# Performance work log

Hardware: AMD Instinct MI355X
Metric: run time of the kernel (lower is better)

Reference implementation:

```python
import jax
import jax.numpy as jnp
from jax import lax
import numpy as np

D_MODEL = 1024
BATCH = 32
SEQ = 2048
DEPTH = 4

GRID_W = 64
N_MIXERS = 3
HEAD_DIM = 64
D_FF = 4 * D_MODEL
D_PLE = 256
NA_HEADS = D_MODEL // HEAD_DIM
NA_KH_MAX = 8
NA_KW = 16
GQA_HEADS = D_MODEL // HEAD_DIM
GQA_KV_HEADS = GQA_HEADS // 4
GQA_GROUP = GQA_HEADS // GQA_KV_HEADS
Q_BLOCK = 128
ROPE_THETA = 10000.0
ML_HEADS = 8
ML_DV = D_MODEL // ML_HEADS
ML_DQK = ML_DV // 2
ML_CHUNK = 64
N_A = (DEPTH + N_MIXERS - 1) // N_MIXERS
N_B = (DEPTH + N_MIXERS - 2) // N_MIXERS
N_C = DEPTH // N_MIXERS
DN_ALPHA = (2 * DEPTH) ** 0.25
DN_BETA = (8 * DEPTH) ** -0.25
EPS = 1e-6


def layer_norm(x, g, b):
    xf = x.astype(jnp.float32)
    mu = jnp.mean(xf, -1, keepdims=True)
    var = jnp.mean(jnp.square(xf - mu), -1, keepdims=True)
    return ((xf - mu) * lax.rsqrt(var + EPS) * g.astype(jnp.float32) + b.astype(jnp.float32)).astype(x.dtype)


def rms_norm(x, g):
    xf = x.astype(jnp.float32)
    return xf * lax.rsqrt(jnp.mean(jnp.square(xf), -1, keepdims=True) + EPS) * g.astype(jnp.float32)


def neighborhood_attention(x, w_qkv, rpb, w_o):
    bsz, seq, _ = x.shape
    rows = seq // GRID_W
    kh = min(NA_KH_MAX, rows)
    qkv = (x @ w_qkv).reshape(bsz, rows, GRID_W, 3, NA_HEADS, HEAD_DIM)
    q = qkv[:, :, :, 0] * HEAD_DIM ** -0.5
    k = qkv[:, :, :, 1]
    v = qkv[:, :, :, 2]
    col = np.arange(GRID_W)
    c0 = np.clip(col - NA_KW // 2, 0, GRID_W - NA_KW)
    col_in = (col[None, :] >= c0[:, None]) & (col[None, :] < c0[:, None] + NA_KW)
    dc = np.clip(col[None, :] - col[:, None], 1 - NA_KW, NA_KW - 1) + NA_KW - 1

    def row_block(r):
        r0 = jnp.clip(r - kh // 2, 0, rows - kh)
        q_r = lax.dynamic_index_in_dim(q, r, axis=1, keepdims=False)
        k_b = lax.dynamic_slice_in_dim(k, r0, kh, axis=1)
        v_b = lax.dynamic_slice_in_dim(v, r0, kh, axis=1)
        s = jnp.einsum('bqhd,bakhd->bhqak', q_r, k_b, preferred_element_type=jnp.float32)
        dr = r0 + jnp.arange(kh) - r + NA_KH_MAX - 1
        bias = rpb[:, dr[None, :, None], dc[:, None, :]].astype(jnp.float32)
        s = jnp.where(col_in[:, None, :], s + bias, -jnp.inf)
        pr = jax.nn.softmax(s, axis=(-2, -1))
        return jnp.einsum('bhqak,bakhd->bqhd', pr.astype(v.dtype), v_b)

    out = lax.map(row_block, jnp.arange(rows))
    return jnp.moveaxis(out, 0, 1).reshape(bsz, seq, D_MODEL) @ w_o


def axial_rope_tables(seq):
    t = jnp.arange(seq)
    row = (t // GRID_W).astype(jnp.float32)
    col = (t % GRID_W).astype(jnp.float32)
    n_pairs = HEAD_DIM // 4
    inv = ROPE_THETA ** (-jnp.arange(n_pairs, dtype=jnp.float32) / n_pairs)
    ang = jnp.concatenate([row[:, None] * inv, col[:, None] * inv], -1)
    return jnp.cos(ang), jnp.sin(ang)


def apply_rope(x, cos, sin):
    shape = (x.shape[1],) + (1,) * (x.ndim - 3) + (cos.shape[-1],)
    c = cos.reshape(shape)
    s = sin.reshape(shape)
    x0, x1 = x[..., 0::2], x[..., 1::2]
    return jnp.stack([x0 * c - x1 * s, x0 * s + x1 * c], -1).reshape(x.shape)


def gqa_axial(x, w_qkv, q_norm, k_norm, w_o):
    bsz, seq, _ = x.shape
    kvd = GQA_KV_HEADS * HEAD_DIM
    qkv = x @ w_qkv
    q = qkv[..., :D_MODEL].reshape(bsz, seq, GQA_KV_HEADS, GQA_GROUP, HEAD_DIM)
    k = qkv[..., D_MODEL:D_MODEL + kvd].reshape(bsz, seq, GQA_KV_HEADS, HEAD_DIM)
    v = qkv[..., D_MODEL + kvd:].reshape(bsz, seq, GQA_KV_HEADS, HEAD_DIM)
    cos, sin = axial_rope_tables(seq)
    q = (apply_rope(rms_norm(q, q_norm), cos, sin) * HEAD_DIM ** -0.5).astype(x.dtype)
    k = apply_rope(rms_norm(k, k_norm), cos, sin).astype(x.dtype)
    n_blk = seq // Q_BLOCK
    qb = jnp.moveaxis(q.reshape(bsz, n_blk, Q_BLOCK, GQA_KV_HEADS, GQA_GROUP, HEAD_DIM), 1, 0)

    def block(q_blk):
        s = jnp.einsum('bqkgd,bskd->bkgqs', q_blk, k, preferred_element_type=jnp.float32)
        pr = jax.nn.softmax(s, axis=-1)
        return jnp.einsum('bkgqs,bskd->bqkgd', pr.astype(v.dtype), v)

    out = lax.map(block, qb)
    return jnp.moveaxis(out, 0, 1).reshape(bsz, seq, D_MODEL) @ w_o


def mlstm_scan(q, k, v, log_i, log_f):
    bsz, nh, seq, dqk = q.shape
    dv = v.shape[-1]
    nc, L = seq // ML_CHUNK, ML_CHUNK
    qc, kc, vc = [jnp.moveaxis(a.reshape(bsz, nh, nc, L, a.shape[-1]), 2, 0) for a in (q, k, v)]
    ic, fc = [jnp.moveaxis(a.reshape(bsz, nh, nc, L), 2, 0) for a in (log_i, log_f)]
    tri = jnp.tril(jnp.ones((L, L), bool))

    def step(carry, xs):
        C, n, m = carry
        q_, k_, v_, li, lf = xs
        b = jnp.cumsum(lf, axis=-1)
        d = jnp.where(tri, b[..., :, None] - b[..., None, :] + li[..., None, :], -jnp.inf)
        inter = b + m[..., None]
        m_t = jnp.maximum(jnp.max(d, -1), inter)
        w = jnp.exp(d - m_t[..., None])
        s_inter = jnp.exp(inter - m_t)
        qk = jnp.einsum('bhtd,bhsd->bhts', q_, k_) * w
        num = s_inter[..., None] * jnp.einsum('bhtd,bhdv->bhtv', q_, C) + jnp.einsum('bhts,bhsv->bhtv', qk, v_)
        den = s_inter * jnp.einsum('bhtd,bhd->bht', q_, n) + jnp.sum(qk, -1)
        h = num / jnp.maximum(jnp.abs(den), jnp.exp(-m_t))[..., None]
        b_last = b[..., -1]
        g = b_last[..., None] - b + li
        m_new = jnp.maximum(b_last + m, jnp.max(g, -1))
        decay = jnp.exp(b_last + m - m_new)
        wk = jnp.exp(g - m_new[..., None])[..., None] * k_
        C_new = decay[..., None, None] * C + jnp.einsum('bhsd,bhsv->bhdv', wk, v_)
        n_new = decay[..., None] * n + jnp.sum(wk, -2)
        return (C_new, n_new, m_new), h

    init = (jnp.zeros((bsz, nh, dqk, dv), jnp.float32), jnp.zeros((bsz, nh, dqk), jnp.float32),
            jnp.zeros((bsz, nh), jnp.float32))
    _, h = lax.scan(step, init, (qc, kc, vc, ic, fc))
    return jnp.moveaxis(h, 0, 2).reshape(bsz, nh, seq, dv)


def mlstm_mixer(x, w_in, b_gates, norm_g, w_o):
    bsz, seq, _ = x.shape
    qk_w = ML_HEADS * ML_DQK
    z = x @ w_in

    def heads(a, dh):
        return a.reshape(bsz, seq, ML_HEADS, dh).transpose(0, 2, 1, 3).astype(jnp.float32)

    q = heads(z[..., :qk_w], ML_DQK) * ML_DQK ** -0.5
    k = heads(z[..., qk_w:2 * qk_w], ML_DQK)
    v = heads(z[..., 2 * qk_w:2 * qk_w + D_MODEL], ML_DV)
    o = jax.nn.sigmoid(z[..., 2 * qk_w + D_MODEL:2 * qk_w + 2 * D_MODEL].astype(jnp.float32))
    gates = (z[..., 2 * qk_w + 2 * D_MODEL:].astype(jnp.float32) + b_gates.astype(jnp.float32))
    gates = gates.reshape(bsz, seq, 4, ML_HEADS).transpose(2, 0, 3, 1)
    i_fw, f_fw, i_bw, f_bw = gates[0], gates[1], gates[2], gates[3]
    h_fw = mlstm_scan(q, k, v, i_fw, jax.nn.log_sigmoid(f_fw))
    flip = lambda a: jnp.flip(a, axis=2)
    h_bw = flip(mlstm_scan(flip(q), flip(k), flip(v), flip(i_bw), flip(jax.nn.log_sigmoid(f_bw))))
    h = (h_fw + h_bw).transpose(0, 2, 1, 3)
    h = rms_norm(h, norm_g.reshape(ML_HEADS, ML_DV)).reshape(bsz, seq, D_MODEL)
    return (o * h).astype(x.dtype) @ w_o


def setup_inputs(seed: int = 0) -> dict:
    key = jax.random.key(seed)
    ks = jax.random.split(key, 24)
    f32 = jnp.float32

    def dense(k, shape, scale=1.0):
        return jax.random.normal(k, shape, f32) * (shape[-2] ** -0.5) * scale

    def gain(k, shape):
        return 1.0 + 0.02 * jax.random.normal(k, shape, f32)

    def small(k, shape):
        return 0.02 * jax.random.normal(k, shape, f32)

    x = jax.random.normal(ks[0], (BATCH, SEQ, D_MODEL), f32)
    p = jax.random.normal(ks[1], (DEPTH, BATCH, SEQ, D_PLE), f32)
    na_scale = jnp.concatenate([jnp.ones((2 * D_MODEL,), f32), jnp.full((D_MODEL,), DN_BETA, f32)])
    na_w_qkv = dense(ks[2], (N_A, D_MODEL, 3 * D_MODEL)) * na_scale
    na_rpb = small(ks[3], (N_A, NA_HEADS, 2 * NA_KH_MAX - 1, 2 * NA_KW - 1))
    na_w_o = dense(ks[4], (N_A, D_MODEL, D_MODEL), DN_BETA)
    kvd = GQA_KV_HEADS * HEAD_DIM
    gq_scale = jnp.concatenate([jnp.ones((D_MODEL + kvd,), f32), jnp.full((kvd,), DN_BETA, f32)])
    gq_w_qkv = dense(ks[5], (N_B, D_MODEL, D_MODEL + 2 * kvd)) * gq_scale
    gq_q_norm = gain(ks[6], (N_B, HEAD_DIM))
    gq_k_norm = gain(ks[7], (N_B, HEAD_DIM))
    gq_w_o = dense(ks[8], (N_B, D_MODEL, D_MODEL), DN_BETA)
    ml_cols = 2 * ML_HEADS * ML_DQK + 2 * D_MODEL + 4 * ML_HEADS
    ml_w_in = dense(ks[9], (N_C, D_MODEL, ml_cols))
    f_bias = jnp.linspace(3.0, 6.0, ML_HEADS, dtype=f32)
    zero_b = jnp.zeros((ML_HEADS,), f32)
    ml_b_gates = (0.1 * jax.random.normal(ks[10], (N_C, 4, ML_HEADS), f32)
                  + jnp.stack([zero_b, f_bias, zero_b, f_bias])).reshape(N_C, 4 * ML_HEADS)
    ml_norm_g = gain(ks[11], (N_C, D_MODEL))
    ml_w_o = dense(ks[12], (N_C, D_MODEL, D_MODEL), DN_BETA)
    ln1_g = gain(ks[13], (DEPTH, D_MODEL))
    ln1_b = small(ks[14], (DEPTH, D_MODEL))
    w_ff1 = dense(ks[15], (DEPTH, D_MODEL, D_FF))
    w_ff2 = dense(ks[16], (DEPTH, D_FF, D_MODEL), DN_BETA)
    ln2_g = gain(ks[17], (DEPTH, D_MODEL))
    ln2_b = small(ks[18], (DEPTH, D_MODEL))
    w_ple_gate = dense(ks[19], (DEPTH, D_MODEL, D_MODEL))
    w_ple_proj = dense(ks[20], (DEPTH, D_PLE, D_MODEL), DN_BETA)
    return {'x': x, 'p': p, 'na_w_qkv': na_w_qkv, 'na_rpb': na_rpb, 'na_w_o': na_w_o,
            'gq_w_qkv': gq_w_qkv, 'gq_q_norm': gq_q_norm, 'gq_k_norm': gq_k_norm, 'gq_w_o': gq_w_o,
            'ml_w_in': ml_w_in, 'ml_b_gates': ml_b_gates, 'ml_norm_g': ml_norm_g, 'ml_w_o': ml_w_o,
            'ln1_g': ln1_g, 'ln1_b': ln1_b, 'w_ff1': w_ff1, 'w_ff2': w_ff2, 'ln2_g': ln2_g, 'ln2_b': ln2_b,
            'w_ple_gate': w_ple_gate, 'w_ple_proj': w_ple_proj}


def reference(x, p, na_w_qkv, na_rpb, na_w_o, gq_w_qkv, gq_q_norm, gq_k_norm, gq_w_o,
              ml_w_in, ml_b_gates, ml_norm_g, ml_w_o, ln1_g, ln1_b, w_ff1, w_ff2, ln2_g, ln2_b,
              w_ple_gate, w_ple_proj):
    for i in range(DEPTH):
        kind, j = i % N_MIXERS, i // N_MIXERS
        if kind == 0:
            mix = neighborhood_attention(x, na_w_qkv[j], na_rpb[j], na_w_o[j])
        elif kind == 1:
            mix = gqa_axial(x, gq_w_qkv[j], gq_q_norm[j], gq_k_norm[j], gq_w_o[j])
        else:
            mix = mlstm_mixer(x, ml_w_in[j], ml_b_gates[j], ml_norm_g[j], ml_w_o[j])
        x = layer_norm(DN_ALPHA * x + mix, ln1_g[i], ln1_b[i])
        hid = jnp.square(jax.nn.relu(x @ w_ff1[i]))
        ple = jax.nn.sigmoid(x @ w_ple_gate[i]) * (p[i] @ w_ple_proj[i])
        x = layer_norm(DN_ALPHA * x + hid @ w_ff2[i] + ple, ln2_g[i], ln2_b[i])
    return x
```

## Files before the change

kernel.hip:

```cpp
#include <hip/hip_runtime.h>
#include <hip/hip_cooperative_groups.h>
#include <cstdio>
#include <cstdint>
namespace cg = cooperative_groups;
namespace pg8 {
#define PG8_LAS __attribute__((address_space(3)))
typedef unsigned short bf16_t;
typedef short bf16x8 __attribute__((ext_vector_type(8)));
typedef float f32x4 __attribute__((ext_vector_type(4)));
typedef unsigned u32x4 __attribute__((ext_vector_type(4)));
constexpr int BM = 256, BK = 64, HALF = 128, HTB = HALF * BK * 2  , STAGE_BYTES = 8 * HTB, NXCD = 8, WGM = 8;

__host__ __device__ __forceinline__ int lds_byte(int r, int c) { const int st = (r >> 4) * 2 + (c >> 5), rr = r & 15, cc = c & 31, ob = rr * 64 + cc * 2; return st * 1024 + (ob ^ (((ob >> 9) & 1) << 5)); }
__host__ __device__ __forceinline__ void stage_rc(int b, int& R, int& C) { const int st = b / 1024, sb = b % 1024, swz = sb ^ (((sb >> 9) & 1) << 5); R = (st >> 1) * 16 + swz / 64; C = (st & 1) * 32 + (swz % 64) / 2; }
__host__ __device__ __forceinline__ int perm32(int rho) { const int n = rho >> 4, i = rho & 15; return 8 * (i >> 2) + 4 * n + (i & 3); }

struct Unit { int pm, pn; };
struct Gemm { const bf16_t* A; const bf16_t* Bt; int M, N, K; };

struct StaticOrder {
    int nM, nN, nwg, G, c;
    __host__ __device__ void init(int M, int N, int G_, int c_) { nM = M / BM; nN = N / BM; nwg = nM * nN; G = G_; c = c_; }
    __host__ __device__ bool next(int i, Unit& u) const {
        const long L = (long)i * G + c; if (L >= nwg) return false;
// ... 401 lines not shown
    STEP(pB0,pB1,pA0,pA1,t,true,true,true);     WAIT_BAR(2); RESC(); ROT();
    STEP(pA0,pA1,pB0,pB1,t+1,true,true,true);   WAIT_BAR(2); RESC(); ROT();
  }
  #undef CMASK
  #define CMASK(P0,P1,t) do{}while(0)
  #define ENDW(tt) do{ if((tt)+3<NT){WAIT_BAR(2);} else if((tt)+2<NT){WAIT_BAR(1);} else {WAIT_BAR(0);} }while(0)
  for(;t+1<NT;t+=2){
    STEP(pB0,pB1,pA0,pA1,t,(t+3<NT),(t+1<NT),(t+1<NT));       ENDW(t);   RESC(); ROT();
    STEP(pA0,pA1,pB0,pB1,t+1,(t+4<NT),(t+2<NT),(t+2<NT));     ENDW(t+1); RESC(); ROT();
  }
  STEP(pB0,pB1,pA0,pA1,NT-1,false,false,false); RESC();
  { float sacc=pB0[0]+pB0[1]; _Pragma("unroll") for(int r=2;r<16;++r)sacc+=pB0[r]; _Pragma("unroll") for(int r=0;r<16;++r)sacc+=pB1[r]; l_reg+=sacc;
    pw0=(u32x4){PKW(pB0,0),PKW(pB0,2),PKW(pB0,4),PKW(pB0,6)};pw1=(u32x4){PKW(pB0,8),PKW(pB0,10),PKW(pB0,12),PKW(pB0,14)};pw2=(u32x4){PKW(pB1,0),PKW(pB1,2),PKW(pB1,4),PKW(pB1,6)};pw3=(u32x4){PKW(pB1,8),PKW(pB1,10),PKW(pB1,12),PKW(pB1,14)};
    SBAR(); pv(o,vb0+sl_cur,PAF(0),PAF(1),PAF(2),PAF(3)); }
  #undef PKW
  #undef PAF
  #undef VFR
  #undef PIN
  #undef MX3
  #undef GAPA
  #undef GAPB
  #undef EX
  #undef VRD
  #undef KRD
  #undef STEP
  #undef ENDW
  {auto rr=__builtin_amdgcn_permlane32_swap(__float_as_uint(l_reg),__float_as_uint(l_reg),false,false);l_reg=__uint_as_float(rr[0])+__uint_as_float(rr[1]);}
  if(hi==0)wsf[32+r32]=l_reg;asm volatile("s_waitcnt lgkmcnt(0)":::"memory");
  float rli[16];
  #pragma unroll
  for(int r=0;r<16;++r)rli[r]=__builtin_amdgcn_rcpf(wsf[32+crow(r,hi)]);
  bf16*Ow=O+(rowbase+q0+wid*QBLK)*OP+h*D;
  { bf16*stg=(bf16*)(shm+LDS_OST)+wid*2048;
    #pragma unroll
    for(int r=0;r<16;++r){const int orow=crow(r,hi);
      #pragma unroll
      for(int d0=0;d0<2;++d0)stg[orow*64+d0*32+r32]=__float2bfloat16(o[d0][r]*rli[r]);}
    asm volatile("s_waitcnt lgkmcnt(0)":::"memory");
    #pragma unroll
    for(int i=0;i<4;++i){const int row=i*8+(lane>>3),ch=lane&7; const u32x4 v=*(const u32x4*)(stg+row*64+ch*8); ATTN_STORE16(Ow+(long)row*OP+ch*8,v);} }
  asm volatile("s_waitcnt lgkmcnt(0)\n\ts_barrier":::"memory");
  #undef DMA_K
  #undef DMA_V
  #undef CMASK
  #undef START
  #undef RESC
  #undef ROT
}
constexpr int ATTN_LDS_BYTES=LDS_BYTES;
struct AttnTensors { const bf16* Q; const bf16* K; const bf16* V; bf16* O; };
struct AttnUnit { int bh; int qb; };
struct StaticOrder {
  int vcu,G;
  __device__ __forceinline__ explicit StaticOrder(int grid,int block):vcu((grid%8==0)?(block%8)*(grid/8)+block/8:block),G(grid){}
  __device__ __forceinline__ bool next(int i,AttnUnit&u)const{ const int x=i*G+vcu; if(x>=BATCH*NHEAD*NQB)return false; u.bh=x>>3; u.qb=x&7; return true; }
  __device__ __forceinline__ void a_ready(const AttnUnit&)const{}
  __device__ __forceinline__ void done(const AttnUnit&)const{}
};
template<class Sched,int THRL=8> __device__ __forceinline__ void attn_phase(char*lds,const AttnTensors&T,const Sched&S){
  AttnUnit u;
  for(int i=0;S.next(i,u);++i){ S.a_ready(u); attn_unit<THRL>(u.bh/NHEAD,u.bh%NHEAD,u.qb,T.Q,T.K,T.V,T.O,lds); S.done(u); }
}
#undef SBAR
#undef WAIT_BAR
}
constexpr int NWAVES = 8;
#ifndef DEPTH_
#define DEPTH_ 4
#endif
constexpr int M = 65536, D = 1024, SEQ = 2048, NBATCH = 32, FF = 4096, DPLE = 256, DEPTH = DEPTH_;
constexpr float DN_ALPHA = 1.6817928305074290f;
constexpr float LN_EPS = 1e-6f;
constexpr size_t MiB = 1u << 20;
constexpr size_t WS_W = 2 * MiB;
constexpr size_t WS_WIN = WS_W, WS_WO = WS_W + 28 * MiB, WS_W1G = WS_W + 36 * MiB, WS_W2 = WS_W + 76 * MiB, WS_WP = WS_W + 108 * MiB;
constexpr size_t WS_XN = 114 * MiB;
constexpr size_t WS_PB = 242 * MiB;
constexpr size_t WS_GATES = 274 * MiB;
constexpr size_t WS_QKV = 282 * MiB;
constexpr size_t WS_O = 698 * MiB;
constexpr size_t WS_PP = 826 * MiB;
constexpr size_t WS_H = 282 * MiB;
constexpr size_t WS_END = 954 * MiB;
constexpr int LDS_BYTES = 147456;

#define GAS __attribute__((address_space(1)))
#define LAS __attribute__((address_space(3)))
typedef unsigned short bf16;
typedef unsigned v4u __attribute__((ext_vector_type(4)));
typedef float f32x4 __attribute__((ext_vector_type(4)));
typedef short bf16x8 __attribute__((ext_vector_type(8)));
#define LDS_WAIT() asm volatile("s_waitcnt lgkmcnt(0)" ::: "memory")
__device__ __forceinline__ unsigned f2bf(float f) { unsigned u = __builtin_bit_cast(unsigned, f); return (u + 0x7fffu + ((u >> 16) & 1u)) >> 16; }
__device__ __forceinline__ unsigned pk2(float lo, float hi) { return f2bf(lo) | (f2bf(hi) << 16); }
__device__ __forceinline__ float bf2f(unsigned short h) { return __uint_as_float(((unsigned)h) << 16); }
__device__ __forceinline__ f32x4 mfma16(bf16x8 a, bf16x8 b, f32x4 c) { return __builtin_amdgcn_mfma_f32_16x16x32_bf16(a, b, c, 0, 0, 0); }
__device__ __forceinline__ float wave_sum(float v) {
#pragma unroll
    for (int o = 1; o < 64; o <<= 1) v += __shfl_xor(v, o);
    return v;
}

struct Args { const float* in[21]; float* out; unsigned char* ws; int skip, pad; };

__device__ __forceinline__ void p0_transpose_item(const float* W, int K, int N, bf16* WT, int row_off, LAS float* scr, int item, int lane) {
    const int nblk = N / 32, kb = item / nblk, nb = item % nblk, k0 = 64 * kb, n0 = 32 * nb;
#pragma unroll 8
    for (int i = 0; i < 32; ++i) { const int kk = 2 * i + (lane >> 5); scr[kk * 33 + (lane & 31)] = W[(size_t)(k0 + kk) * N + n0 + (lane & 31)]; }
    LDS_WAIT(); asm volatile("" ::: "memory");
    const int c = lane & 7;
#pragma unroll
    for (int j = 0; j < 4; ++j) { const int n = (lane >> 3) + 8 * j; const LAS float* s = scr + (8 * c) * 33 + n;
        v4u o; o.x = pk2(s[0 * 33], s[1 * 33]); o.y = pk2(s[2 * 33], s[3 * 33]); o.z = pk2(s[4 * 33], s[5 * 33]); o.w = pk2(s[6 * 33], s[7 * 33]);
        *(v4u*)(WT + (size_t)(row_off + n0 + n) * K + k0 + 8 * c) = o; }
    LDS_WAIT(); asm volatile("" ::: "memory");
}
struct WDesc { const float* src; int K, N; bf16* dst; int row_off; };
__device__ __forceinline__ WDesc wdesc(const Args& a, int idx) {
    const int l = idx / 6, kind = idx % 6; WDesc w; unsigned char* ws = a.ws;
    if (kind == 0) { w.K = 1024; w.row_off = 0; w.dst = (bf16*)(ws + WS_WIN + (size_t)l * 7 * MiB);
        if (l == 0) { w.src = a.in[2]; w.N = 3072; } else if (l == 1) { w.src = a.in[5]; w.N = 1536; } else if (l == 2) { w.src = a.in[9]; w.N = 3104; } else { w.src = a.in[2] + (size_t)1024 * 3072; w.N = 3072; } }
    else if (kind == 1) { w.K = 1024; w.N = 1024; w.row_off = 0; w.dst = (bf16*)(ws + WS_WO + (size_t)l * 2 * MiB);
        w.src = (l == 0) ? a.in[4] : (l == 1) ? a.in[8] : (l == 2) ? a.in[12] : a.in[4] + (size_t)1024 * 1024; }
    else if (kind == 2) { w.K = 1024; w.N = 4096; w.row_off = 0; w.dst = (bf16*)(ws + WS_W1G + (size_t)l * 10 * MiB); w.src = a.in[15] + (size_t)l * 1024 * 4096; }
    else if (kind == 3) { w.K = 1024; w.N = 1024; w.row_off = 4096; w.dst = (bf16*)(ws + WS_W1G + (size_t)l * 10 * MiB); w.src = a.in[19] + (size_t)l * 1024 * 1024; }
    else if (kind == 4) { w.K = 4096; w.N = 1024; w.row_off = 0; w.dst = (bf16*)(ws + WS_W2 + (size_t)l * 8 * MiB); w.src = a.in[16] + (size_t)l * 4096 * 1024; }
    else { w.K = 256; w.N = 1024; w.row_off = 0; w.dst = (bf16*)(ws + WS_WP + (size_t)l * (MiB / 2)); w.src = a.in[20] + (size_t)l * 256 * 1024; }
    return w;
}
__device__ __forceinline__ void cvt_rows(const float* src, bf16* dst, size_t n, int G) {
    const size_t nth = (size_t)G * 512, n8 = n / 8;
    for (size_t i = (size_t)blockIdx.x * 512 + threadIdx.x; i < n8; i += nth) {
        const f32x4 a = *(const f32x4*)(src + i * 8), b = *(const f32x4*)(src + i * 8 + 4);
        v4u o; o.x = pk2(a[0], a[1]); o.y = pk2(a[2], a[3]); o.z = pk2(b[0], b[1]); o.w = pk2(b[2], b[3]);
        *(v4u*)(dst + i * 8) = o; }
}
__device__ __forceinline__ void prologue_phase(const Args& a, LAS unsigned char* lds, int G) {
    const int tid = threadIdx.x, lane = tid & 63, wave = tid >> 6;
    LAS float* scr = (LAS float*)(lds + wave * 16384);
    const int gw = blockIdx.x * NWAVES + wave, NGW = G * NWAVES;
    for (int idx = 0; idx < 24; ++idx) { const WDesc w = wdesc(a, idx); const int nitems = (w.K / 64) * (w.N / 32);
        for (int it = gw; it < nitems; it += NGW) p0_transpose_item(w.src, w.K, w.N, w.dst, w.row_off, scr, it, lane); }
    {
        v4u* z = (v4u*)((bf16*)(a.ws + WS_WIN + (size_t)2 * 7 * MiB) + (size_t)3104 * 1024); const size_t n16 = (size_t)224 * 1024 * 2 / 16;
        for (size_t i = (size_t)blockIdx.x * 512 + tid; i < n16; i += (size_t)G * 512) z[i] = (v4u){0u, 0u, 0u, 0u}; }
    cvt_rows(a.in[0], (bf16*)(a.ws + WS_XN), (size_t)M * D, G);
    cvt_rows(a.in[1], (bf16*)(a.ws + WS_PB), (size_t)M * DPLE, G);
}
__device__ __forceinline__ void ln_phase_bf(bf16* X, const float* g, const float* bta, float* outf, int G) {
    const int lane = threadIdx.x & 63, wave = threadIdx.x >> 6; const int gw = blockIdx.x * NWAVES + wave, NGW = G * NWAVES;
    f32x4 gv[4], bv[4];
#pragma unroll
    for (int j = 0; j < 4; ++j) { const int c = (j >> 1) * 512 + 8 * lane + (j & 1) * 4; gv[j] = *(const f32x4*)(g + c); bv[j] = *(const f32x4*)(bta + c); }
    for (int m = gw; m < M; m += NGW) {
        bf16* xr = X + (size_t)m * D + 8 * lane;
        const v4u r0 = *(const v4u*)xr, r1 = *(const v4u*)(xr + 512);
        f32x4 v[4];
        v[0] = (f32x4){__uint_as_float(r0.x << 16), __uint_as_float(r0.x & 0xffff0000u), __uint_as_float(r0.y << 16), __uint_as_float(r0.y & 0xffff0000u)};
        v[1] = (f32x4){__uint_as_float(r0.z << 16), __uint_as_float(r0.z & 0xffff0000u), __uint_as_float(r0.w << 16), __uint_as_float(r0.w & 0xffff0000u)};
        v[2] = (f32x4){__uint_as_float(r1.x << 16), __uint_as_float(r1.x & 0xffff0000u), __uint_as_float(r1.y << 16), __uint_as_float(r1.y & 0xffff0000u)};
        v[3] = (f32x4){__uint_as_float(r1.z << 16), __uint_as_float(r1.z & 0xffff0000u), __uint_as_float(r1.w << 16), __uint_as_float(r1.w & 0xffff0000u)};
        float s = 0.f;
#pragma unroll
        for (int j = 0; j < 4; ++j) s += (v[j][0] + v[j][1]) + (v[j][2] + v[j][3]);
        const float mean = wave_sum(s) * (1.f / D); float s2 = 0.f;
#pragma unroll
        for (int j = 0; j < 4; ++j) { v[j] = v[j] - mean; s2 += (v[j][0] * v[j][0] + v[j][1] * v[j][1]) + (v[j][2] * v[j][2] + v[j][3] * v[j][3]); }
        const float rstd = 1.f / sqrtf(wave_sum(s2) * (1.f / D) + LN_EPS);
#pragma unroll
        for (int j = 0; j < 4; ++j) v[j] = v[j] * rstd * gv[j] + bv[j];
        if (outf) { float* o = outf + (size_t)m * D + 8 * lane; *(f32x4*)o = v[0]; *(f32x4*)(o + 4) = v[1]; *(f32x4*)(o + 512) = v[2]; *(f32x4*)(o + 516) = v[3]; }
        else { *(v4u*)xr = (v4u){pk2(v[0][0], v[0][1]), pk2(v[0][2], v[0][3]), pk2(v[1][0], v[1][1]), pk2(v[1][2], v[1][3])};
               *(v4u*)(xr + 512) = (v4u){pk2(v[2][0], v[2][1]), pk2(v[2][2], v[2][3]), pk2(v[3][0], v[3][1]), pk2(v[3][2], v[3][3])}; }
    }
}
__device__ __forceinline__ void na_phase(const bf16* QKV, const float* rpb, bf16* O, LAS unsigned char* lds, int G) {
    const int tid = threadIdx.x, lane = tid & 63, wave = tid >> 6, l15 = lane & 15, quad = lane >> 4;
    LAS bf16* vt = (LAS bf16*)(lds + wave * 5120);
    const int gw = blockIdx.x * NWAVES + wave, NGW = G * NWAVES;
    for (int uid = gw; uid < 65536; uid += NGW) {
        const int jq = uid & 3, h = (uid >> 2) & 15, r = (uid >> 6) & 31, b = uid >> 11;
        const int r0 = min(max(r - 4, 0), 24);
        const int kc0 = (jq == 0) ? 0 : (jq == 1) ? 8 : (jq == 2) ? 24 : 32;
        const size_t tokb = (size_t)b * 2048;
        const int c = jq * 16 + l15, c0 = min(max(c - 8, 0), 48);
        const bf16* qp = QKV + (tokb + r * 64 + c) * 3072 + h * 64 + quad * 8;
        const bf16x8 qf0 = *(const bf16x8*)qp, qf1 = *(const bf16x8*)(qp + 32);
        const float* rp = rpb + h * (15 * 31);
        f32x4 sc[8][2];
        float mx = -INFINITY;
#pragma unroll
        for (int a = 0; a < 8; ++a) {
            const int dr = r0 + a - r + 7;
#pragma unroll
            for (int cb = 0; cb < 2; ++cb) {
                const bf16* kp = QKV + (tokb + (r0 + a) * 64 + kc0 + cb * 16 + l15) * 3072 + 1024 + h * 64 + quad * 8;
                const bf16x8 k0 = *(const bf16x8*)kp, k1 = *(const bf16x8*)(kp + 32);
                f32x4 acc = {0.f, 0.f, 0.f, 0.f};
                acc = mfma16(k0, qf0, acc); acc = mfma16(k1, qf1, acc);
#pragma unroll
                for (int j = 0; j < 4; ++j) { const int kc = kc0 + cb * 16 + quad * 4 + j; const bool valid = (kc >= c0) && (kc < c0 + 16);
                    const int dc = min(max(kc - c + 15, 0), 30);
                    const float bias = rp[dr * 31 + dc];
                    acc[j] = valid ? acc[j] + bias : -INFINITY; mx = fmaxf(mx, acc[j]); }
                sc[a][cb] = acc;
            }
        }
        mx = fmaxf(mx, __shfl_xor(mx, 16)); mx = fmaxf(mx, __shfl_xor(mx, 32));
        float sum = 0.f;
#pragma unroll
        for (int a = 0; a < 8; ++a)
#pragma unroll
            for (int cb = 0; cb < 2; ++cb)
#pragma unroll
                for (int j = 0; j < 4; ++j) { const float p = __expf(sc[a][cb][j] - mx); sc[a][cb][j] = p; sum += p; }
        sum += __shfl_xor(sum, 16); sum += __shfl_xor(sum, 32);
        f32x4 o[4];
#pragma unroll
        for (int db = 0; db < 4; ++db) o[db] = (f32x4){0.f, 0.f, 0.f, 0.f};
        const int key = lane >> 1, half = lane & 1;
        const int kperm = (key < 16) ? ((key >> 2) * 8 + (key & 3)) : (((key - 16) >> 2) * 8 + 4 + (key & 3));
#pragma unroll
        for (int a = 0; a < 8; ++a) {
            const bf16* vp = QKV + (tokb + (r0 + a) * 64 + kc0 + key) * 3072 + 2048 + h * 64 + half * 32;
            bf16x8 vv[4];
#pragma unroll
            for (int i = 0; i < 4; ++i) vv[i] = *(const bf16x8*)(vp + 8 * i);
#pragma unroll
            for (int i = 0; i < 4; ++i)
#pragma unroll
                for (int e = 0; e < 8; ++e) vt[(half * 32 + i * 8 + e) * 40 + kperm] = (bf16)vv[i][e];
            LDS_WAIT();
            bf16x8 pb;
            { const unsigned w0 = pk2(sc[a][0][0], sc[a][0][1]), w1 = pk2(sc[a][0][2], sc[a][0][3]), w2 = pk2(sc[a][1][0], sc[a][1][1]), w3 = pk2(sc[a][1][2], sc[a][1][3]);
              const v4u w = {w0, w1, w2, w3}; pb = __builtin_bit_cast(bf16x8, w); }
#pragma unroll
            for (int db = 0; db < 4; ++db) { const bf16x8 vf = *(const LAS bf16x8*)(vt + (db * 16 + l15) * 40 + quad * 8); o[db] = mfma16(vf, pb, o[db]); }
            LDS_WAIT();
        }
        const float inv = 1.0f / sum;
        bf16* op = O + (tokb + r * 64 + c) * 1024 + h * 64 + quad * 4;
#pragma unroll
        for (int db = 0; db < 4; ++db) { const unsigned long long w = (unsigned long long)pk2(o[db][0] * inv, o[db][1] * inv) | ((unsigned long long)pk2(o[db][2] * inv, o[db][3] * inv) << 32);
            *(unsigned long long*)(op + db * 16) = w; }
    }
}
__device__ __forceinline__ void gq_normrope_phase(bf16* QKV, const float* qn, const float* kn, int G) {
    const size_t total = (size_t)M * 20 * 8, nth = (size_t)G * 512;
    for (size_t g = (size_t)blockIdx.x * 512 + threadIdx.x; g < total; g += nth) {
        const size_t item = g >> 3; const int l8 = (int)(g & 7); const size_t tok = item / 20; const int hv = (int)(item % 20);
        bf16* p = QKV + tok * 1536 + hv * 64 + l8 * 8;
        const v4u raw = *(const v4u*)p; const unsigned rw[4] = {raw.x, raw.y, raw.z, raw.w};
        float x[8]; float ss = 0.f;
#pragma unroll
        for (int e = 0; e < 4; ++e) { x[2 * e] = __uint_as_float(rw[e] << 16); x[2 * e + 1] = __uint_as_float(rw[e] & 0xffff0000u); ss += x[2 * e] * x[2 * e] + x[2 * e + 1] * x[2 * e + 1]; }
        ss += __shfl_xor(ss, 1); ss += __shfl_xor(ss, 2); ss += __shfl_xor(ss, 4);
        const float rinv = 1.0f / sqrtf(ss * (1.f / 64.f) + 1e-6f);
        const float* gvec = ((hv < 16) ? qn : kn) + l8 * 8;
        const int s = (int)(tok & 2047), row = s >> 6, col = s & 63;
        const float scale = (hv < 16) ? (0.125f * 1.4426950408889634f) : 1.0f;
        unsigned ow[4];
#pragma unroll
        for (int pr = 0; pr < 4; ++pr) { const int i = l8 * 4 + pr; const float pos = (float)((i < 16) ? row : col); const int fi = i & 15;
            const float inv = exp2f(-(float)fi * (13.287712379549449f / 16.f)); const float ang = pos * inv;
            float rev = ang * 0.15915494309189535f; rev -= rintf(rev);
            const float sn = __builtin_amdgcn_sinf(rev), cs = __builtin_amdgcn_cosf(rev);
            const float x0 = x[2 * pr] * rinv * gvec[2 * pr], x1 = x[2 * pr + 1] * rinv * gvec[2 * pr + 1];
            ow[pr] = pk2((x0 * cs - x1 * sn) * scale, (x0 * sn + x1 * cs) * scale); }
        *(v4u*)p = (v4u){ow[0], ow[1], ow[2], ow[3]};
    }
}
__device__ __forceinline__ f32x4 tile_mma64(const LAS bf16* A, int arow0, const LAS bf16* Bt, int brow0, f32x4 acc, int l15, int quad) {
    const LAS bf16* ap = A + (arow0 + l15) * 72 + quad * 8; const LAS bf16* bp = Bt + (brow0 + l15) * 72 + quad * 8;
    acc = mfma16(*(const LAS bf16x8*)ap, *(const LAS bf16x8*)bp, acc);
    acc = mfma16(*(const LAS bf16x8*)(ap + 32), *(const LAS bf16x8*)(bp + 32), acc);
    return acc;
}
__device__ __forceinline__ void ml_phase(const bf16* Z, const float* gates, const float* norm_g, bf16* HFW, bf16* O, LAS unsigned char* lds, int G) {
    const int tid = threadIdx.x, lane = tid & 63, wave = tid >> 6, l15 = lane & 15, quad = lane >> 4;
    LAS bf16* Qs = (LAS bf16*)(lds);
    LAS bf16* Ks = (LAS bf16*)(lds + 9216);
    LAS bf16* Vt = (LAS bf16*)(lds + 18432);
    LAS bf16* Kt = (LAS bf16*)(lds + 39168);
    LAS bf16* Ct = (LAS bf16*)(lds + 48384);
    LAS bf16* As = (LAS bf16*)(lds + 69120);
    LAS float* Hs = (LAS float*)(lds + 78336);
    LAS float* vec = (LAS float*)(lds + 112128);
    for (int unit = blockIdx.x; unit < 256; unit += G) {
        const int b = unit >> 3, h = unit & 7; const size_t tokb = (size_t)b * 2048;
        for (int dir = 0; dir < 2; ++dir) {
            for (int i = tid; i < 144 * 72; i += 512) Ct[i] = 0;
            for (int i = tid; i < 16 * 72; i += 512) Vt[128 * 72 + i] = (i < 72) ? (bf16)0x3F80 : (bf16)0;
            f32x4 cst[4], cst8 = {0.f, 0.f, 0.f, 0.f};
#pragma unroll
            for (int i = 0; i < 4; ++i) cst[i] = (f32x4){0.f, 0.f, 0.f, 0.f};
            float m_run = 0.f;
            __syncthreads();
            for (int cs = 0; cs < 32; ++cs) {
                const int t8 = tid >> 3, ch = tid & 7;
                const size_t tok8 = tokb + (size_t)(dir == 0 ? cs * 64 + t8 : 2047 - (cs * 64 + t8));
                {
                    const bf16* zr = Z + tok8 * 3072;
                    *(LAS v4u*)(Qs + t8 * 72 + ch * 8) = *(const v4u*)(zr + h * 64 + ch * 8);
                    *(LAS v4u*)(Ks + t8 * 72 + ch * 8) = *(const v4u*)(zr + 512 + h * 64 + ch * 8);
#pragma unroll
                    for (int i = 0; i < 2; ++i) { const int c16 = ch + 8 * i; const bf16x8 vv = *(const bf16x8*)(zr + 1024 + h * 128 + c16 * 8);
#pragma unroll
                        for (int e = 0; e < 8; ++e) Vt[(c16 * 8 + e) * 72 + t8] = (bf16)vv[e]; }
                }
                if (wave == 0) {
                    const size_t tok = tokb + (size_t)(dir == 0 ? cs * 64 + lane : 2047 - (cs * 64 + lane));
                    const float li = gates[tok * 32 + dir * 16 + h], f = gates[tok * 32 + dir * 16 + 8 + h];
                    const float lf = fminf(f, 0.f) - log1pf(__expf(-fabsf(f)));
                    float bs = lf;
#pragma unroll
                    for (int o = 1; o < 64; o <<= 1) { const float y = __shfl_up(bs, o); if (lane >= o) bs += y; }
                    const float u = li - bs; float pm = u;
#pragma unroll
                    for (int o = 1; o < 64; o <<= 1) { const float y = __shfl_up(pm, o); if (lane >= o) pm = fmaxf(pm, y); }
                    const float Mt = fmaxf(pm, m_run), sint = __expf(m_run - Mt), mt = bs + Mt;
                    vec[lane] = u; vec[64 + lane] = Mt; vec[128 + lane] = sint; vec[192 + lane] = __expf(-mt);
                    m_run = __shfl(mt, 63);
                }
                __syncthreads();
                {
                    const int tb = wave >> 1;
#pragma unroll
// ... 100 lines not shown
        __builtin_amdgcn_s_sleep(1);
        if ((++sp & 255u) == 0u) { if (xb_ld(&bar[XB_TMO])) break; if (sp > XB_SPIN_CAP) { atomicAdd(&bar[XB_TMO], 1u); break; } }
    }
    nloc = mine > 0u ? mine : 1u; nx = cnt > 0u ? cnt : 1u;
}

__device__ __forceinline__ void xcd_barrier(const XcdBarrier& b) {
    asm volatile("s_waitcnt vmcnt(0)" ::: "memory");
    __syncthreads();
    if (threadIdx.x == 0) {
        unsigned* bar = b.bar;
        __builtin_amdgcn_s_waitcnt(0);
        unsigned nloc = b.st[0], nx = b.st[1];
        if (nloc == 0u) { xcd_barrier_complete(bar, b.x, nloc, nx); b.st[0] = nloc; b.st[1] = nx; }
        const unsigned old = xb_add(&bar[XB_XSUB(b.x)], 1u);
        const unsigned gen = old / nloc;
        if (old + 1u == (gen + 1u) * nloc) {
            __builtin_amdgcn_fence(__ATOMIC_RELEASE, "agent");
            asm volatile("s_waitcnt vmcnt(0)" ::: "memory");
            const unsigned og = xb_add(&bar[XB_TOP], 1u);
            const unsigned tg = og / nx;
            if (og + 1u == (tg + 1u) * nx) xb_add(&bar[XB_TOPGEN], 1u);
            else XB_SPIN(xb_ld(&bar[XB_TOPGEN]) == tg, bar);
            __builtin_amdgcn_fence(__ATOMIC_ACQUIRE, "agent");
            xb_add(&bar[XB_XGEN(b.x)], 1u);
            asm volatile("s_waitcnt vmcnt(0)" ::: "memory");
        } else {
            XB_SPIN(xb_ld(&bar[XB_XGEN(b.x)]) == gen, bar);
            __builtin_amdgcn_fence(__ATOMIC_ACQUIRE, "agent");
            asm volatile("s_waitcnt vmcnt(0)" ::: "memory");
        }
    }
    __syncthreads();
}

#define GSYNC() xcd_barrier(bar)
#define SKIP(bit) ((skipmask >> (bit)) & 1)
template <int L> __device__ __forceinline__ void layer_program(const Args& a, LAS unsigned char* lds, unsigned char* lds_raw, const int G, const XcdBarrier& bar, const int skipmask) {
    constexpr int kind = L % 3;
    unsigned char* ws = a.ws;
    bf16* XN = (bf16*)(ws + WS_XN); bf16* QKV = (bf16*)(ws + WS_QKV); bf16* OB = (bf16*)(ws + WS_O); bf16* PP = (bf16*)(ws + WS_PP); bf16* HB = (bf16*)(ws + WS_H);
    if (!SKIP(1)) { const bf16* Win = (const bf16*)(ws + WS_WIN + (size_t)L * 7 * MiB);
        if constexpr (kind == 2) { pg8::Gemm g{XN, Win, M, 3328, D}; pg8::StaticOrder S; S.init(M, 3328, G, (int)blockIdx.x);
            pg8::EpiMl E{QKV, (float*)(ws + WS_GATES), a.in[10]};
            pg8::gemm_phase<pg8::EpiMl, pg8::StaticOrder, true, true>(lds, g, S, E); }
        else { constexpr int N = (kind == 0) ? 3072 : 1536; pg8::Gemm g{XN, Win, M, N, D}; pg8::StaticOrder S; S.init(M, N, G, (int)blockIdx.x);
            pg8::EpiPlain E{QKV, N, (kind == 0) ? 1024 : 0, 0.125f};
            pg8::gemm_phase<pg8::EpiPlain, pg8::StaticOrder, true, true>(lds, g, S, E); } }
    if (!SKIP(2)) { pg8::Gemm g{(const bf16*)(ws + WS_PB), (const bf16*)(ws + WS_WP + (size_t)L * (MiB / 2)), M, D, DPLE}; pg8::StaticOrder S; S.init(M, D, G, (int)blockIdx.x);
        pg8::EpiPlain E{PP, D, 0, 1.f};
        pg8::gemm_phase<pg8::EpiPlain, pg8::StaticOrder, true, true>(lds, g, S, E); }
    GSYNC();
    if constexpr (kind == 1) { if (!SKIP(3)) gq_normrope_phase(QKV, a.in[6], a.in[7], G); GSYNC(); }
    if (!SKIP(4)) {
        if constexpr (kind == 0) na_phase(QKV, a.in[3] + (size_t)(L / 3) * 16 * 15 * 31, OB, lds, G);
        else if constexpr (kind == 1) { const attn_body::AttnTensors AT{(const attn_body::bf16*)QKV, (const attn_body::bf16*)(QKV + 1024), (const attn_body::bf16*)(QKV + 1280), (attn_body::bf16*)OB};
            const attn_body::StaticOrder S(G, (int)blockIdx.x); attn_body::attn_phase<attn_body::StaticOrder>((char*)lds_raw, AT, S); }
        else ml_phase(QKV, (const float*)(ws + WS_GATES), a.in[11], (bf16*)a.out, OB, lds, G);
    }
    GSYNC();
    if (!SKIP(5)) { pg8::Gemm g{OB, (const bf16*)(ws + WS_WO + (size_t)L * 2 * MiB), M, D, D}; pg8::StaticOrder S; S.init(M, D, G, (int)blockIdx.x);
        pg8::EpiResidBf E{XN, nullptr, DN_ALPHA};
        pg8::gemm_phase<pg8::EpiResidBf, pg8::StaticOrder, true, true>(lds, g, S, E); }
    GSYNC();
    if (!SKIP(6)) ln_phase_bf(XN, a.in[13] + (size_t)L * D, a.in[14] + (size_t)L * D, nullptr, G);
    GSYNC();
    if (!SKIP(7)) { pg8::Gemm g{XN, (const bf16*)(ws + WS_W1G + (size_t)L * 10 * MiB), M, FF + D, D}; pg8::StaticOrder S; S.init(M, FF + D, G, (int)blockIdx.x);
        pg8::EpiFf1 E{HB, PP};
        pg8::gemm_phase<pg8::EpiFf1, pg8::StaticOrder, true, true>(lds, g, S, E); }
    GSYNC();
    if (!SKIP(8)) { pg8::Gemm g{HB, (const bf16*)(ws + WS_W2 + (size_t)L * 8 * MiB), M, D, FF}; pg8::StaticOrder S; S.init(M, D, G, (int)blockIdx.x);
        pg8::EpiResidBf E{XN, PP, DN_ALPHA};
        pg8::gemm_phase<pg8::EpiResidBf, pg8::StaticOrder, true, true>(lds, g, S, E); }
    GSYNC();
    if (!SKIP(9)) { ln_phase_bf(XN, a.in[17] + (size_t)L * D, a.in[18] + (size_t)L * D, (L + 1 < DEPTH) ? nullptr : a.out, G);
        if constexpr (L + 1 < DEPTH) cvt_rows(a.in[1] + (size_t)(L + 1) * M * DPLE, (bf16*)(ws + WS_PB), (size_t)M * DPLE, G); }
    if constexpr (L + 1 < DEPTH) GSYNC();
}
__global__ void __launch_bounds__(NWAVES * 64, 2) fwd_megakernel(Args a) {
    extern __shared__ __attribute__((aligned(16))) unsigned char lds_raw[];
    LAS unsigned char* lds = (LAS unsigned char*)lds_raw;
    cg::grid_group grid = cg::this_grid();
    const int G = gridDim.x;
    { volatile LAS unsigned* z = (volatile LAS unsigned*)(lds + 131072); if (threadIdx.x < 64) z[threadIdx.x] = 0u; }
    __syncthreads();
    const XcdBarrier bar = xcd_barrier_post((unsigned*)a.ws + 4096, (volatile LAS unsigned*)(lds + 131072 + 64));
#ifdef PROBE_SKIP
    {
        const int skipmask = a.skip;
        if (!SKIP(0)) prologue_phase(a, lds, G);
        GSYNC();
        layer_program<0>(a, lds, lds_raw, G, bar, skipmask); GSYNC();
        layer_program<1>(a, lds, lds_raw, G, bar, skipmask); GSYNC();
        layer_program<2>(a, lds, lds_raw, G, bar, skipmask); GSYNC();
        layer_program<3>(a, lds, lds_raw, G, bar, skipmask); GSYNC();
    }
#endif
    {
        const int skipmask = a.pad;
        if (!SKIP(0)) prologue_phase(a, lds, G);
        grid.sync();
        layer_program<0>(a, lds, lds_raw, G, bar, skipmask);
        layer_program<1>(a, lds, lds_raw, G, bar, skipmask);
        layer_program<2>(a, lds, lds_raw, G, bar, skipmask);
        layer_program<3>(a, lds, lds_raw, G, bar, skipmask);
    }
}
#undef SKIP

extern "C" void kernel_launch(void* const* d_in, const int* in_sizes, int n_in, void* d_out, int out_size, void* d_ws, size_t ws_size, hipStream_t stream) {
    static int grid = 0;
    if (grid == 0) {
        if (n_in != 21 || out_size != M * D || ws_size < WS_END) { fprintf(stderr, "kernel_launch: unexpected shapes (n_in %d, out %d, ws %zu)\n", n_in, out_size, ws_size); grid = -1; return; }
        int dev = 0, cus = 0, per_cu = 0;
        hipGetDevice(&dev); hipDeviceGetAttribute(&cus, hipDeviceAttributeMultiprocessorCount, dev);
        if (hipFuncSetAttribute((const void*)fwd_megakernel, hipFuncAttributeMaxDynamicSharedMemorySize, LDS_BYTES) != hipSuccess) { fprintf(stderr, "kernel_launch: hipFuncSetAttribute failed\n"); grid = -1; return; }
        if (hipOccupancyMaxActiveBlocksPerMultiprocessor(&per_cu, (const void*)fwd_megakernel, NWAVES * 64, LDS_BYTES) != hipSuccess || per_cu < 1) per_cu = 1;
        (void)hipGetLastError();
        grid = cus * per_cu;
        fprintf(stderr, "kernel_launch: grid %d (cus %d x %d)\n", grid, cus, per_cu);
    }
    if (grid < 0) return;
    Args a{};
    for (int i = 0; i < 21; ++i) a.in[i] = (const float*)d_in[i];
    a.out = (float*)d_out; a.ws = (unsigned char*)d_ws;
#ifdef PROBE_SKIP
    a.skip = PROBE_SKIP;
#else
    a.skip = 0;
#endif
    a.pad = 0;
    if (hipMemsetAsync(d_ws, 0, 65536, stream) != hipSuccess) { fprintf(stderr, "kernel_launch: hipMemsetAsync failed\n"); return; }
    void* args[] = {&a};
    const hipError_t e = hipLaunchCooperativeKernel((const void*)fwd_megakernel, dim3(grid), dim3(NWAVES * 64), args, LDS_BYTES, stream);
    if (e != hipSuccess) fprintf(stderr, "kernel_launch: cooperative launch failed: %s (grid %d)\n", hipGetErrorString(e), grid);
}
```

Baseline: 10.51 ms.

## Restructure neighbourhood attention as per-(batch,head) blocks with sliding LDS K/V window

The neighbourhood-attention phase now assigns one (batch, head) pair to each workgroup instead of one (query row, column quarter) unit per wave. Each workgroup stages an 8-row K/V window into swizzled LDS and slides it one row at a time while walking the 32 query rows. It also caches the relative-position bias across rows and splits the 8 key rows between two wave halves, whose softmax partials are merged through LDS. This removes repeated global loads of the same K/V rows across neighbouring query rows, at the cost of more LDS (raised to 160 KiB, which may reduce occupancy), per-row block barriers, and less parallel granularity (512 units).

```diff
diff --git a/kernel.hip b/kernel.hip
--- a/kernel.hip
+++ b/kernel.hip
@@ -507,7 +507,7 @@
 constexpr size_t WS_PP = 826 * MiB;
 constexpr size_t WS_H = 282 * MiB;
 constexpr size_t WS_END = 954 * MiB;
-constexpr int LDS_BYTES = 147456;
+constexpr int LDS_BYTES = 163840, LDS_CTL = LDS_BYTES - 512;
 
 #define GAS __attribute__((address_space(1)))
 #define LAS __attribute__((address_space(3)))
@@ -599,75 +599,104 @@
                *(v4u*)(xr + 512) = (v4u){pk2(v[2][0], v[2][1]), pk2(v[2][2], v[2][3]), pk2(v[3][0], v[3][1]), pk2(v[3][2], v[3][3])}; }
     }
 }
+typedef unsigned long long u64_t;
 __device__ __forceinline__ void na_phase(const bf16* QKV, const float* rpb, bf16* O, LAS unsigned char* lds, int G) {
     const int tid = threadIdx.x, lane = tid & 63, wave = tid >> 6, l15 = lane & 15, quad = lane >> 4;
-    LAS bf16* vt = (LAS bf16*)(lds + wave * 5120);
-    const int gw = blockIdx.x * NWAVES + wave, NGW = G * NWAVES;
-    for (int uid = gw; uid < 65536; uid += NGW) {
-        const int jq = uid & 3, h = (uid >> 2) & 15, r = (uid >> 6) & 31, b = uid >> 11;
-        const int r0 = min(max(r - 4, 0), 24);
-        const int kc0 = (jq == 0) ? 0 : (jq == 1) ? 8 : (jq == 2) ? 24 : 32;
-        const size_t tokb = (size_t)b * 2048;
-        const int c = jq * 16 + l15, c0 = min(max(c - 8, 0), 48);
-        const bf16* qp = QKV + (tokb + r * 64 + c) * 3072 + h * 64 + quad * 8;
-        const bf16x8 qf0 = *(const bf16x8*)qp, qf1 = *(const bf16x8*)(qp + 32);
+    const int jq = wave & 3, half = wave >> 2;
+    LAS unsigned char* Kimg = lds;
+    LAS unsigned char* Vimg = lds + 65536;
+    LAS float* scr = (LAS float*)(lds + 131072);
+    const int kc0 = (jq == 0) ? 0 : (jq == 1) ? 8 : (jq == 2) ? 24 : 32;
+    const int c = jq * 16 + l15, c0 = min(max(c - 8, 0), 48);
+    const int scol = tid >> 3, sch = tid & 7;
+    for (int bh = blockIdx.x; bh < 512; bh += G) {
+        const int b = bh >> 4, h = bh & 15; const size_t tokb = (size_t)b * 2048;
+        const bf16* kbase = QKV + (tokb + scol) * 3072 + 1024 + h * 64 + sch * 8;
+        const bf16* qbase = QKV + (tokb + c) * 3072 + h * 64 + quad * 8;
         const float* rp = rpb + h * (15 * 31);
-        f32x4 sc[8][2];
-        float mx = -INFINITY;
-#pragma unroll
-        for (int a = 0; a < 8; ++a) {
-            const int dr = r0 + a - r + 7;
-#pragma unroll
-            for (int cb = 0; cb < 2; ++cb) {
-                const bf16* kp = QKV + (tokb + (r0 + a) * 64 + kc0 + cb * 16 + l15) * 3072 + 1024 + h * 64 + quad * 8;
-                const bf16x8 k0 = *(const bf16x8*)kp, k1 = *(const bf16x8*)(kp + 32);
-                f32x4 acc = {0.f, 0.f, 0.f, 0.f};
-                acc = mfma16(k0, qf0, acc); acc = mfma16(k1, qf1, acc);
-#pragma unroll
-                for (int j = 0; j < 4; ++j) { const int kc = kc0 + cb * 16 + quad * 4 + j; const bool valid = (kc >= c0) && (kc < c0 + 16);
-                    const int dc = min(max(kc - c + 15, 0), 30);
-                    const float bias = rp[dr * 31 + dc];
-                    acc[j] = valid ? acc[j] + bias : -INFINITY; mx = fmaxf(mx, acc[j]); }
-                sc[a][cb] = acc;
-            }
+        __syncthreads();
+#define NA_STAGE_WRITE(kv, vv, slot) do { const int kidx_ = (slot) * 64 + scol; \
+            *(LAS v4u*)(Kimg + kidx_ * 128 + ((sch ^ (kidx_ & 7)) * 16)) = (kv); \
+            const unsigned vw_[4] = {(vv).x, (vv).y, (vv).z, (vv).w}; \
+            _Pragma("unroll") for (int e_ = 0; e_ < 8; ++e_) { const int dh_ = sch * 8 + e_; \
+                *(LAS bf16*)(Vimg + ((slot) * 64 + dh_) * 128 + (((scol >> 2) ^ (dh_ & 15)) * 8) + (scol & 3) * 2) = (bf16)((e_ & 1) ? (vw_[e_ >> 1] >> 16) : (vw_[e_ >> 1] & 0xffffu)); } } while (0)
+#pragma unroll
+        for (int g4 = 0; g4 < 2; ++g4) { v4u kk[4], vv[4];
+#pragma unroll
+            for (int i = 0; i < 4; ++i) { const bf16* p = kbase + (size_t)(g4 * 4 + i) * 64 * 3072; kk[i] = *(const v4u*)p; vv[i] = *(const v4u*)(p + 1024); }
+#pragma unroll
+            for (int i = 0; i < 4; ++i) NA_STAGE_WRITE(kk[i], vv[i], g4 * 4 + i); }
+        bf16x8 qn0 = *(const bf16x8*)qbase, qn1 = *(const bf16x8*)(qbase + 32);
+        __syncthreads();
+        int prev_off = 1000; f32x4 bt[4][2];
+#pragma unroll
+        for (int ai = 0; ai < 4; ++ai) { bt[ai][0] = (f32x4){0.f, 0.f, 0.f, 0.f}; bt[ai][1] = (f32x4){0.f, 0.f, 0.f, 0.f}; }
+        for (int r = 0; r < 32; ++r) {
+            const int r0 = min(max(r - 4, 0), 24);
+            const bf16x8 qf0 = qn0, qf1 = qn1;
+            const bool slide = (r + 1 < 32) && (min(max(r - 3, 0), 24) != r0);
+            v4u nk = {0u, 0u, 0u, 0u}, nv = {0u, 0u, 0u, 0u};
+            if (slide) { const bf16* p = kbase + (size_t)(r0 + 8) * 64 * 3072; nk = *(const v4u*)p; nv = *(const v4u*)(p + 1024); }
+            if (r + 1 < 32) { const bf16* p = qbase + (size_t)(r + 1) * 64 * 3072; qn0 = *(const bf16x8*)p; qn1 = *(const bf16x8*)(p + 32); }
+            const int off = r0 - r;
+            if (off != prev_off) { prev_off = off;
+#pragma unroll
+                for (int ai = 0; ai < 4; ++ai) { const int dr = off + half * 4 + ai + 7;
+#pragma unroll
+                    for (int cb = 0; cb < 2; ++cb)
+#pragma unroll
+                        for (int j = 0; j < 4; ++j) { const int kc = kc0 + cb * 16 + quad * 4 + j; const bool valid = (kc >= c0) && (kc < c0 + 16);
+                            const int dc = min(max(kc - c + 15, 0), 30); const float bias = rp[dr * 31 + dc]; bt[ai][cb][j] = valid ? bias : -INFINITY; } } }
+            f32x4 sc[4][2]; float mx = -INFINITY;
+#pragma unroll
+            for (int ai = 0; ai < 4; ++ai) { const int slot = (r0 + half * 4 + ai) & 7;
+#pragma unroll
+                for (int cb = 0; cb < 2; ++cb) { const int kidx = slot * 64 + kc0 + cb * 16 + l15; const LAS unsigned char* ka = Kimg + kidx * 128;
+                    const bf16x8 k0 = *(const LAS bf16x8*)(ka + ((quad ^ (kidx & 7)) * 16)), k1 = *(const LAS bf16x8*)(ka + (((quad + 4) ^ (kidx & 7)) * 16));
+                    f32x4 acc = {0.f, 0.f, 0.f, 0.f}; acc = mfma16(k0, qf0, acc); acc = mfma16(k1, qf1, acc);
+                    acc = acc + bt[ai][cb];
+                    mx = fmaxf(fmaxf(fmaxf(mx, acc[0]), fmaxf(acc[1], acc[2])), acc[3]); sc[ai][cb] = acc; } }
+            mx = fmaxf(mx, __shfl_xor(mx, 16)); mx = fmaxf(mx, __shfl_xor(mx, 32));
+            float sum = 0.f;
+#pragma unroll
+            for (int ai = 0; ai < 4; ++ai)
+#pragma unroll
+                for (int cb = 0; cb < 2; ++cb)
+#pragma unroll
+                    for (int j = 0; j < 4; ++j) { const float p = __expf(sc[ai][cb][j] - mx); sc[ai][cb][j] = p; sum += p; }
+            sum += __shfl_xor(sum, 16); sum += __shfl_xor(sum, 32);
+            f32x4 o[4];
+#pragma unroll
+            for (int db = 0; db < 4; ++db) o[db] = (f32x4){0.f, 0.f, 0.f, 0.f};
+#pragma unroll
+            for (int ai = 0; ai < 4; ++ai) { const int slot = (r0 + half * 4 + ai) & 7;
+                const v4u pw = {pk2(sc[ai][0][0], sc[ai][0][1]), pk2(sc[ai][0][2], sc[ai][0][3]), pk2(sc[ai][1][0], sc[ai][1][1]), pk2(sc[ai][1][2], sc[ai][1][3])};
+                const bf16x8 pb = __builtin_bit_cast(bf16x8, pw);
+                const int ch = (kc0 >> 2) + quad;
+#pragma unroll
+                for (int db = 0; db < 4; ++db) { const LAS unsigned char* va = Vimg + (slot * 64 + db * 16 + l15) * 128;
+                    const u64_t lo = *(const LAS u64_t*)(va + ((ch ^ l15) * 8)), hi = *(const LAS u64_t*)(va + (((ch + 4) ^ l15) * 8));
+                    const v4u vw = {(unsigned)lo, (unsigned)(lo >> 32), (unsigned)hi, (unsigned)(hi >> 32)};
+                    o[db] = mfma16(__builtin_bit_cast(bf16x8, vw), pb, o[db]); } }
+            if (half == 1) { LAS float* s = scr + jq * 18 * 64 + lane; s[0] = mx; s[64] = sum;
+#pragma unroll
+                for (int db = 0; db < 4; ++db)
+#pragma unroll
+                    for (int j = 0; j < 4; ++j) s[(2 + db * 4 + j) * 64] = o[db][j]; }
+            __syncthreads();
+            if (half == 0) { const LAS float* s = scr + jq * 18 * 64 + lane; const float m1 = s[0], l1 = s[64];
+                const float m = fmaxf(mx, m1), f0 = __expf(mx - m), f1 = __expf(m1 - m); const float inv = 1.0f / (sum * f0 + l1 * f1);
+                const float g0 = f0 * inv, g1 = f1 * inv;
+                bf16* op = O + (tokb + r * 64 + c) * 1024 + h * 64 + quad * 4;
+#pragma unroll
+                for (int db = 0; db < 4; ++db) { float v[4];
+#pragma unroll
+                    for (int j = 0; j < 4; ++j) v[j] = o[db][j] * g0 + s[(2 + db * 4 + j) * 64] * g1;
+                    *(u64_t*)(op + db * 16) = (u64_t)pk2(v[0], v[1]) | ((u64_t)pk2(v[2], v[3]) << 32); } }
+            if (slide) NA_STAGE_WRITE(nk, nv, r0 & 7);
+            __syncthreads();
         }
-        mx = fmaxf(mx, __shfl_xor(mx, 16)); mx = fmaxf(mx, __shfl_xor(mx, 32));
-        float sum = 0.f;
-#pragma unroll
-        for (int a = 0; a < 8; ++a)
-#pragma unroll
-            for (int cb = 0; cb < 2; ++cb)
-#pragma unroll
-                for (int j = 0; j < 4; ++j) { const float p = __expf(sc[a][cb][j] - mx); sc[a][cb][j] = p; sum += p; }
-        sum += __shfl_xor(sum, 16); sum += __shfl_xor(sum, 32);
-        f32x4 o[4];
-#pragma unroll
-        for (int db = 0; db < 4; ++db) o[db] = (f32x4){0.f, 0.f, 0.f, 0.f};
-        const int key = lane >> 1, half = lane & 1;
-        const int kperm = (key < 16) ? ((key >> 2) * 8 + (key & 3)) : (((key - 16) >> 2) * 8 + 4 + (key & 3));
-#pragma unroll
-        for (int a = 0; a < 8; ++a) {
-            const bf16* vp = QKV + (tokb + (r0 + a) * 64 + kc0 + key) * 3072 + 2048 + h * 64 + half * 32;
-            bf16x8 vv[4];
-#pragma unroll
-            for (int i = 0; i < 4; ++i) vv[i] = *(const bf16x8*)(vp + 8 * i);
-#pragma unroll
-            for (int i = 0; i < 4; ++i)
-#pragma unroll
-                for (int e = 0; e < 8; ++e) vt[(half * 32 + i * 8 + e) * 40 + kperm] = (bf16)vv[i][e];
-            LDS_WAIT();
-            bf16x8 pb;
-            { const unsigned w0 = pk2(sc[a][0][0], sc[a][0][1]), w1 = pk2(sc[a][0][2], sc[a][0][3]), w2 = pk2(sc[a][1][0], sc[a][1][1]), w3 = pk2(sc[a][1][2], sc[a][1][3]);
-              const v4u w = {w0, w1, w2, w3}; pb = __builtin_bit_cast(bf16x8, w); }
-#pragma unroll
-            for (int db = 0; db < 4; ++db) { const bf16x8 vf = *(const LAS bf16x8*)(vt + (db * 16 + l15) * 40 + quad * 8); o[db] = mfma16(vf, pb, o[db]); }
-            LDS_WAIT();
-        }
-        const float inv = 1.0f / sum;
-        bf16* op = O + (tokb + r * 64 + c) * 1024 + h * 64 + quad * 4;
-#pragma unroll
-        for (int db = 0; db < 4; ++db) { const unsigned long long w = (unsigned long long)pk2(o[db][0] * inv, o[db][1] * inv) | ((unsigned long long)pk2(o[db][2] * inv, o[db][3] * inv) << 32);
-            *(unsigned long long*)(op + db * 16) = w; }
+#undef NA_STAGE_WRITE
     }
 }
 __device__ __forceinline__ void gq_normrope_phase(bf16* QKV, const float* qn, const float* kn, int G) {
@@ -934,18 +963,21 @@
     LAS unsigned char* lds = (LAS unsigned char*)lds_raw;
     cg::grid_group grid = cg::this_grid();
     const int G = gridDim.x;
-    { volatile LAS unsigned* z = (volatile LAS unsigned*)(lds + 131072); if (threadIdx.x < 64) z[threadIdx.x] = 0u; }
+    { volatile LAS unsigned* z = (volatile LAS unsigned*)(lds + LDS_CTL); if (threadIdx.x < 64) z[threadIdx.x] = 0u; }
     __syncthreads();
-    const XcdBarrier bar = xcd_barrier_post((unsigned*)a.ws + 4096, (volatile LAS unsigned*)(lds + 131072 + 64));
+    const XcdBarrier bar = xcd_barrier_post((unsigned*)a.ws + 4096, (volatile LAS unsigned*)(lds + LDS_CTL + 64));
 #ifdef PROBE_SKIP
+#ifndef PROBE_LAYERS
+#define PROBE_LAYERS 15
+#endif
     {
         const int skipmask = a.skip;
         if (!SKIP(0)) prologue_phase(a, lds, G);
         GSYNC();
-        layer_program<0>(a, lds, lds_raw, G, bar, skipmask); GSYNC();
-        layer_program<1>(a, lds, lds_raw, G, bar, skipmask); GSYNC();
-        layer_program<2>(a, lds, lds_raw, G, bar, skipmask); GSYNC();
-        layer_program<3>(a, lds, lds_raw, G, bar, skipmask); GSYNC();
+        if ((PROBE_LAYERS >> 0) & 1) layer_program<0>(a, lds, lds_raw, G, bar, skipmask); GSYNC();
+        if ((PROBE_LAYERS >> 1) & 1) layer_program<1>(a, lds, lds_raw, G, bar, skipmask); GSYNC();
+        if ((PROBE_LAYERS >> 2) & 1) layer_program<2>(a, lds, lds_raw, G, bar, skipmask); GSYNC();
+        if ((PROBE_LAYERS >> 3) & 1) layer_program<3>(a, lds, lds_raw, G, bar, skipmask); GSYNC();
     }
 #endif
     {
```

After: 9.662 ms. 8.1% less time.
